# Kernel optimization log

Hardware: AMD Instinct MI355X
Metric: run time of the kernel (lower is better)

The kernel has to match this reference:

```python
import math
import jax
import jax.numpy as jnp
from jax import lax

D_MODEL = 1024
BATCH = 2
SEQ = 8192
DEPTH = 2

GRID_W = 64
CTX_LEN = 256
HEAD_DIM = 64
BRANCH_WIDTH = D_MODEL // 2
N_BRANCH = 4
DIFF_HEADS = BRANCH_WIDTH // (2 * HEAD_DIM)
NA_HEADS = BRANCH_WIDTH // HEAD_DIM
NA_KH = 8
NA_KW = 16
GQA_Q_HEADS = BRANCH_WIDTH // HEAD_DIM
GQA_KV_HEADS = 2
SWA_Q_HEADS = BRANCH_WIDTH // HEAD_DIM
SWA_KV_HEADS = 2
SWA_WINDOW = 128
Q_BLOCK = 128
D_FF = ((8 * D_MODEL // 3 + 255) // 256) * 256
FFN_RES_WEIGHT = 0.5
ROPE_THETA = 10000.0
NORM_EPS = 1e-6
N_MOD = 9


def _segments():
    widths = [
        ("a_q", DIFF_HEADS * 2 * HEAD_DIM), ("a_k", DIFF_HEADS * 2 * HEAD_DIM), ("a_v", DIFF_HEADS * 2 * HEAD_DIM),
        ("b_q", NA_HEADS * HEAD_DIM), ("b_k", NA_HEADS * HEAD_DIM), ("b_v", NA_HEADS * HEAD_DIM),
        ("c_q", GQA_Q_HEADS * HEAD_DIM), ("c_k", GQA_KV_HEADS * HEAD_DIM), ("c_v", GQA_KV_HEADS * HEAD_DIM),
        ("d_q", SWA_Q_HEADS * HEAD_DIM), ("d_k", SWA_KV_HEADS * HEAD_DIM), ("d_v", SWA_KV_HEADS * HEAD_DIM),
    ] + [("gate%d" % i, D_MODEL) for i in range(N_BRANCH)]
    seg, off = {}, 0
    for name, w in widths:
        seg[name] = (off, off + w)
        off += w
    return seg, off


def rms_norm(x, g):
    xf = x.astype(jnp.float32)
    y = xf * lax.rsqrt(jnp.mean(jnp.square(xf), axis=-1, keepdims=True) + NORM_EPS)
    return (y * g.astype(jnp.float32)).astype(x.dtype)


def swiglu(u, wg, wu, wd):
    return (jax.nn.silu(u @ wg) * (u @ wu)) @ wd


def rope_2d_tables(n_tok):
    t = jnp.arange(n_tok, dtype=jnp.int32)
    row = (t // GRID_W).astype(jnp.float32)
    col = (t % GRID_W).astype(jnp.float32)
    n_freq = HEAD_DIM // 4
    inv_freq = ROPE_THETA ** (-jnp.arange(n_freq, dtype=jnp.float32) / n_freq)
    ang = jnp.stack([row[:, None] * inv_freq, col[:, None] * inv_freq], axis=1)
    return jnp.cos(ang), jnp.sin(ang)


def apply_rope_2d(x, cos, sin):
    xf = x.astype(jnp.float32).reshape(x.shape[:-1] + (2, 2, HEAD_DIM // 4))
    x1, x2 = xf[..., 0, :], xf[..., 1, :]
    out = jnp.stack([x1 * cos - x2 * sin, x2 * cos + x1 * sin], axis=-2)
    return out.reshape(x.shape).astype(x.dtype)


def _heads(t, n):
    b, s, _ = t.shape
    return t.reshape(b, s, n, -1).transpose(0, 2, 1, 3)


def _gqa_heads(t, n_kv):
    b, s, _ = t.shape
    return t.reshape(b, s, n_kv, -1, HEAD_DIM).transpose(0, 2, 3, 1, 4)


def _merge(t):
    b, h, s, d = t.shape
    return t.transpose(0, 2, 1, 3).reshape(b, s, h * d)


def _merge_gqa(t):
    b, n, g, s, d = t.shape
    return t.transpose(0, 3, 1, 2, 4).reshape(b, s, n * g * d)


def _diff_split(t):
    b, s, _ = t.shape
    t = t.reshape(b, s, DIFF_HEADS, 2, HEAD_DIM).transpose(3, 0, 2, 1, 4)
    return t[0], t[1]


def _to_blocks(t, axis):
    shp = t.shape
    t = t.reshape(shp[:axis] + (shp[axis] // Q_BLOCK, Q_BLOCK) + shp[axis + 1:])
    return jnp.moveaxis(t, axis, 0)


def _from_blocks(t, axis):
    t = jnp.moveaxis(t, 0, axis)
    shp = t.shape
    return t.reshape(shp[:axis] + (shp[axis] * shp[axis + 1],) + shp[axis + 2:])


def _diff_attend(q1, q2, k1, k2, v, lam):
    scale = HEAD_DIM ** -0.5
    s1 = jnp.einsum('bhqd,bhkd->bhqk', q1, k1).astype(jnp.float32) * scale
    s2 = jnp.einsum('bhqd,bhkd->bhqk', q2, k2).astype(jnp.float32) * scale
    a = jax.nn.softmax(s1, axis=-1) - lam * jax.nn.softmax(s2, axis=-1)
    return jnp.einsum('bhqk,bhkd->bhqd', a.astype(v.dtype), v)


def _mha(q, k, v):
    s = jnp.einsum('bhqd,bhkd->bhqk', q, k).astype(jnp.float32) * HEAD_DIM ** -0.5
    p = jax.nn.softmax(s, axis=-1).astype(v.dtype)
    return jnp.einsum('bhqk,bhkd->bhqd', p, v)


def _gqa_attend(q, k, v, sink_ng=None):
    s = jnp.einsum('bngqd,bnkd->bngqk', q, k).astype(jnp.float32) * HEAD_DIM ** -0.5
    if sink_ng is None:
        p = jax.nn.softmax(s, axis=-1)
    else:
        sk = jnp.broadcast_to(sink_ng[None, :, :, None, None], s.shape[:-1] + (1,))
        p = jax.nn.softmax(jnp.concatenate([s, sk], axis=-1), axis=-1)[..., :-1]
    return jnp.einsum('bngqk,bnkd->bngqd', p.astype(v.dtype), v)


def neighbourhood_attention(q, k, v, k_ctx, v_ctx, rel_bias):
    b, h, s, d = q.shape
    rows = s // GRID_W
    kh, kw = min(NA_KH, rows), min(NA_KW, GRID_W)
    scale = d ** -0.5
    qg = q.reshape(b, h, rows, GRID_W, d)
    kg = k.reshape(b, h, rows, GRID_W, d)
    vg = v.reshape(b, h, rows, GRID_W, d)
    r_idx = jnp.arange(rows, dtype=jnp.int32)
    row_start = jnp.clip(r_idx - kh // 2, 0, rows - kh)
    cq = jnp.arange(GRID_W, dtype=jnp.int32)
    col_idx = jnp.clip(cq - kw // 2, 0, GRID_W - kw)[:, None] + jnp.arange(kw, dtype=jnp.int32)
    col_bias_idx = col_idx - cq[:, None] + (NA_KW - 1)

    def one_row(args):
        q_row, r, r0 = args
        k_slab = lax.dynamic_slice_in_dim(kg, r0, kh, axis=2)
        v_slab = lax.dynamic_slice_in_dim(vg, r0, kh, axis=2)
        k_win = k_slab[:, :, :, col_idx]
        v_win = v_slab[:, :, :, col_idx]
        s_loc = jnp.einsum('bhqd,bhrqkd->bhqrk', q_row, k_win).astype(jnp.float32) * scale
        row_bias_idx = r0 + jnp.arange(kh, dtype=jnp.int32) - r + (NA_KH - 1)
        bias = rel_bias[:, row_bias_idx[None, :, None], col_bias_idx[:, None, :]]
        s_loc = (s_loc + bias.astype(jnp.float32)[None]).reshape(b, h, GRID_W, kh * kw)
        s_ctx = jnp.einsum('bhqd,bhcd->bhqc', q_row, k_ctx).astype(jnp.float32) * scale
        p = jax.nn.softmax(jnp.concatenate([s_loc, s_ctx], axis=-1), axis=-1).astype(v.dtype)
        p_loc = p[..., :kh * kw].reshape(b, h, GRID_W, kh, kw)
        return (jnp.einsum('bhqrk,bhrqkd->bhqd', p_loc, v_win)
                + jnp.einsum('bhqc,bhcd->bhqd', p[..., kh * kw:], v_ctx))

    out = lax.map(one_row, (jnp.moveaxis(qg, 2, 0), r_idx, row_start))
    return jnp.moveaxis(out, 0, 2).reshape(b, h, s, d)


def sliding_window_attention(q, k, v, k_ctx, v_ctx, sink_ng):
    b, n, g, s, d = q.shape
    nb = s // Q_BLOCK
    scale = d ** -0.5
    qb = q.reshape(b, n, g, nb, Q_BLOCK, d)

    def band(t):
        tp = jnp.pad(t.reshape(b, n, nb, Q_BLOCK, d), ((0, 0), (0, 0), (1, 1), (0, 0), (0, 0)))
        return jnp.concatenate([tp[:, :, :-2], tp[:, :, 1:-1], tp[:, :, 2:]], axis=3)

    kb, vb = band(k), band(v)
    qi = jnp.arange(Q_BLOCK, dtype=jnp.int32)
    kj = jnp.arange(3 * Q_BLOCK, dtype=jnp.int32)
    in_window = jnp.abs(kj[None, :] - Q_BLOCK - qi[:, None]) <= SWA_WINDOW
    kpos = (jnp.arange(nb, dtype=jnp.int32)[:, None] - 1) * Q_BLOCK + kj[None, :]
    mask = in_window[None] & ((kpos >= 0) & (kpos < s))[:, None, :]
    s_band = jnp.einsum('bngxqd,bnxkd->bngxqk', qb, kb).astype(jnp.float32) * scale
    s_band = jnp.where(mask, s_band, -jnp.inf)
    s_ctx = jnp.einsum('bngxqd,bncd->bngxqc', qb, k_ctx).astype(jnp.float32) * scale
    s_sink = jnp.broadcast_to(sink_ng[None, :, :, None, None, None], s_ctx.shape[:-1] + (1,))
    p = jax.nn.softmax(jnp.concatenate([s_band, s_ctx, s_sink], axis=-1), axis=-1).astype(v.dtype)
    nk, nc = 3 * Q_BLOCK, k_ctx.shape[2]
    o = (jnp.einsum('bngxqk,bnxkd->bngxqd', p[..., :nk], vb)
         + jnp.einsum('bngxqc,bncd->bngxqd', p[..., nk:nk + nc], v_ctx))
    return o.reshape(b, n, g, s, d)


def token_mixer(u_x, u_c, w_in, w_branch, w_out, diff_lambda, diff_subln, na_bias, qk_gain, sink,
                lam_init, cos, sin, need_ctx):
    seg, _ = _segments()

    def proj(u, name):
        a, bnd = seg[name]
        return u @ w_in[:, a:bnd]

    ys_x, ys_c = [], []

    dl = diff_lambda.astype(jnp.float32)
    lam = jnp.exp(jnp.sum(dl[0] * dl[1])) - jnp.exp(jnp.sum(dl[2] * dl[3])) + lam_init
    q1, q2 = _diff_split(proj(u_x, 'a_q'))
    k1, k2 = _diff_split(proj(u_x, 'a_k'))
    k1c, k2c = _diff_split(proj(u_c, 'a_k'))
    vac = _heads(proj(u_c, 'a_v'), DIFF_HEADS)
    q1, q2 = apply_rope_2d(q1, cos, sin), apply_rope_2d(q2, cos, sin)
    k1_all = jnp.concatenate([apply_rope_2d(k1, cos, sin), k1c], axis=2)
    k2_all = jnp.concatenate([apply_rope_2d(k2, cos, sin), k2c], axis=2)
    va_all = jnp.concatenate([_heads(proj(u_x, 'a_v'), DIFF_HEADS), vac], axis=2)
    o = lax.map(lambda qq: _diff_attend(qq[0], qq[1], k1_all, k2_all, va_all, lam),
                (_to_blocks(q1, 2), _to_blocks(q2, 2)))
    ys_x.append(_merge(rms_norm(_from_blocks(o, 2), diff_subln) * (1.0 - lam_init)))
    if need_ctx:
        q1c, q2c = _diff_split(proj(u_c, 'a_q'))
        oc = _diff_attend(q1c, q2c, k1c, k2c, vac, lam)
        ys_c.append(_merge(rms_norm(oc, diff_subln) * (1.0 - lam_init)))

    kbc = _heads(proj(u_c, 'b_k'), NA_HEADS)
    vbc = _heads(proj(u_c, 'b_v'), NA_HEADS)
    ob = neighbourhood_attention(_heads(proj(u_x, 'b_q'), NA_HEADS), _heads(proj(u_x, 'b_k'), NA_HEADS),
                                 _heads(proj(u_x, 'b_v'), NA_HEADS), kbc, vbc, na_bias)
    ys_x.append(_merge(ob))
    if need_ctx:
        ys_c.append(_merge(_mha(_heads(proj(u_c, 'b_q'), NA_HEADS), kbc, vbc)))

    qc_ = apply_rope_2d(rms_norm(_gqa_heads(proj(u_x, 'c_q'), GQA_KV_HEADS), qk_gain[0]), cos, sin)
    kc_ = apply_rope_2d(rms_norm(_heads(proj(u_x, 'c_k'), GQA_KV_HEADS), qk_gain[1]), cos, sin)
    kcc = rms_norm(_heads(proj(u_c, 'c_k'), GQA_KV_HEADS), qk_gain[1])
    vcc = _heads(proj(u_c, 'c_v'), GQA_KV_HEADS)
    kc_all = jnp.concatenate([kc_, kcc], axis=2)
    vc_all = jnp.concatenate([_heads(proj(u_x, 'c_v'), GQA_KV_HEADS), vcc], axis=2)
    oc_ = lax.map(lambda qb: _gqa_attend(qb, kc_all, vc_all), _to_blocks(qc_, 3))
    ys_x.append(_merge_gqa(_from_blocks(oc_, 3)))
    if need_ctx:
        qcc = rms_norm(_gqa_heads(proj(u_c, 'c_q'), GQA_KV_HEADS), qk_gain[0])
        ys_c.append(_merge_gqa(_gqa_attend(qcc, kcc, vcc)))

    sink_ng = sink.astype(jnp.float32).reshape(SWA_KV_HEADS, SWA_Q_HEADS // SWA_KV_HEADS)
# ... rest of the reference not shown
```

## Files before the change

### kernel.hip

```cpp
#include <hip/hip_runtime.h>
#include <hip/hip_cooperative_groups.h>
#include <cstdio>
namespace cg = cooperative_groups;

typedef unsigned short u16;
typedef short bf16x8 __attribute__((ext_vector_type(8)));
typedef short s16x4 __attribute__((ext_vector_type(4)));
typedef float f32x16 __attribute__((ext_vector_type(16)));
typedef float f32x2 __attribute__((ext_vector_type(2)));
typedef __bf16 bf16x2v __attribute__((ext_vector_type(2)));
typedef unsigned u32x4 __attribute__((ext_vector_type(4)));
typedef unsigned u32x2 __attribute__((ext_vector_type(2)));

#define DI __device__ __forceinline__

#ifndef MK_MULTI
#define MK_MULTI 0
#endif
#define REP_GEMM 1
#define REP_ATT 1
#define REP_SYNC 1
#define REP_INIT 1
#define REP_ROW0 1

// ... 132 lines not shown
  float* sm = sm0 + half * 8320;
  const int j0 = jbase + 2 * half, j1 = jbase + 2 * half + 1;
  const int r = tid >> 4, c4 = tid & 15;
  const bool two = j1 >= 0;
  const ConvJob a = convert_job(p, l, j0);
  const ConvJob b = convert_job(p, l, two ? j1 : j0);
  float4 va[4], vb[4];
#pragma unroll
  for (int i = 0; i < 4; ++i) va[i] = *(const float4*)(a.src + (size_t)(a.k0 + r + 16 * i) * a.N + a.n0 + c4 * 4);
  if (two) {
#pragma unroll
    for (int i = 0; i < 4; ++i) vb[i] = *(const float4*)(b.src + (size_t)(b.k0 + r + 16 * i) * b.N + b.n0 + c4 * 4);
  }
#pragma unroll
  for (int i = 0; i < 4; ++i) {
    float* d = sm + (r + 16 * i) * 65 + c4 * 4;
    d[0] = va[i].x; d[1] = va[i].y; d[2] = va[i].z; d[3] = va[i].w;
  }
  if (two) {
#pragma unroll
    for (int i = 0; i < 4; ++i) {
      float* d = sm + 4160 + (r + 16 * i) * 65 + c4 * 4;
      d[0] = vb[i].x; d[1] = vb[i].y; d[2] = vb[i].z; d[3] = vb[i].w;
    }
  }
  __syncthreads();
#pragma unroll
  for (int t = 0; t < 2; ++t) {
    if (t == 1 && !two) break;
    const ConvJob& c = t ? b : a;
    const float* st = sm + t * 4160;
#pragma unroll
    for (int i = 0; i < 2; ++i) {
      const int n = (tid >> 3) + 32 * i, k8 = tid & 7;
      u32x4 o;
#pragma unroll
      for (int j = 0; j < 4; ++j) o[j] = pack2(st[(k8 * 8 + 2 * j) * 65 + n], st[(k8 * 8 + 2 * j + 1) * 65 + n]);
      const int nn = mapcol(c.mode, c.n0 + n);
      *(u32x4*)(c.dst + (size_t)nn * c.ldd + c.k0 + k8 * 8) = o;
    }
  }
  __syncthreads();
}

DI void phase_init(const Params& p, char* smem) {
  if (blockIdx.x == 0 && threadIdx.x == 0) {
    float* lam = (float*)(p.ws + OFF_MISC + 64);
    for (int l = 0; l < 2; ++l) {
      const float* dl = p.diff_lambda + l * 256;
      float s01 = 0.f, s23 = 0.f;
      for (int i = 0; i < 64; ++i) { s01 += dl[i] * dl[64 + i]; s23 += dl[128 + i] * dl[192 + i]; }
      const float lam_init = 0.8f - 0.6f * expf(-0.3f * (float)l);
      lam[l] = expf(s01) - expf(s23) + lam_init;
    }
  }
  for (int it = blockIdx.x; it < 288; it += gridDim.x) modgemv_item(p, it, (float*)smem);
  for (int it = blockIdx.x; it < 1792; it += gridDim.x) convert_pair(p, 0, 4 * it, (float*)smem);
}

DI void rowpass(const Params& p, int l, int mode) {
  const int tid = opaque_tid();
  const int lane = tid & 63;
  const int wv = blockIdx.x * 8 + (tid >> 6), nw = gridDim.x * 8;
  const float* MOD = (const float*)(p.ws + OFF_MOD);
  const u16* T = (const u16*)(p.ws + OFF_T);
  u16* U = (u16*)(p.ws + OFF_U);
  float* HC = (float*)(p.ws + OFF_HC);
  int gpost = 0, gidx = 0, gpre = 0, sh = 0; float coef = 0.f;
  if (mode == 0) { gpre = 0; sh = 0; }
  else if (mode == 1) { gpost = 1; gidx = 2; coef = 0.5f; gpre = 2; sh = 3; }
  else if (mode == 2) { gpost = 3; gidx = 5; coef = 1.0f; gpre = 4; sh = 6; }
  else { gpost = 5; gidx = 8; coef = 0.5f; gpre = 0; sh = 0; }
  const int ln = (mode == 3) ? l + 1 : l;
  const bool has_u = ln < 2;
  const int nrows = (l == 1 && mode >= 2) ? ML : MT;
  for (int row = wv; row < nrows; row += nw) {
    const bool lat = row < ML;
    const int vi = lat ? (row >> 13) : 2;
    float* hp = lat ? p.out + (size_t)row * 1024 : HC + (size_t)(row - ML) * 1024;
    float4 h[4];
    if (mode == 0) {
      const float* sp = lat ? p.x + (size_t)row * 1024 : p.ctx + (size_t)(row - ML) * 1024;
#pragma unroll
      for (int i = 0; i < 4; ++i) h[i] = *(const float4*)(sp + 4 * lane + 256 * i);
    } else {
      float4 t[4];
      const u16* tp = T + (size_t)row * 1024;
      const float* hsrc = (l == 0 && mode == 1) ? (lat ? p.x + (size_t)row * 1024 : p.ctx + (size_t)(row - ML) * 1024) : (const float*)hp;
      float ss = 0.f;
#pragma unroll
      for (int i = 0; i < 4; ++i) {
        h[i] = *(const float4*)(hsrc + 4 * lane + 256 * i);
        const u32x2 tv = *(const u32x2*)(tp + 4 * lane + 256 * i);
        t[i] = make_float4(__uint_as_float(tv[0] << 16), __uint_as_float(tv[0] & 0xffff0000u),
                           __uint_as_float(tv[1] << 16), __uint_as_float(tv[1] & 0xffff0000u));
        ss += t[i].x * t[i].x + t[i].y * t[i].y + t[i].z * t[i].z + t[i].w * t[i].w;
      }
      ss = wave_sum(ss);
      const float rstd = rsqrtf(ss * (1.f / 1024.f) + EPSN) * coef;
      const float* gate = MOD + (size_t)(l * 3 + vi) * 9216 + gidx * 1024;
      const float* gp = p.norm_gain + (size_t)(l * 6 + gpost) * 1024;
#pragma unroll
      for (int i = 0; i < 4; ++i) {
        const float4 ga = *(const float4*)(gate + 4 * lane + 256 * i);
        const float4 gg = *(const float4*)(gp + 4 * lane + 256 * i);
        h[i].x += ga.x * (t[i].x * rstd * gg.x);
        h[i].y += ga.y * (t[i].y * rstd * gg.y);
        h[i].z += ga.z * (t[i].z * rstd * gg.z);
        h[i].w += ga.w * (t[i].w * rstd * gg.w);
        *(float4*)(hp + 4 * lane + 256 * i) = h[i];
      }
    }
    if (has_u) {
      float ss = 0.f;
#pragma unroll
      for (int i = 0; i < 4; ++i) ss += h[i].x * h[i].x + h[i].y * h[i].y + h[i].z * h[i].z + h[i].w * h[i].w;
      ss = wave_sum(ss);
      const float rstd = rsqrtf(ss * (1.f / 1024.f) + EPSN);
      const float* modn = MOD + (size_t)(ln * 3 + vi) * 9216;
      const float* gq = p.norm_gain + (size_t)(ln * 6 + gpre) * 1024;
#pragma unroll
      for (int i = 0; i < 4; ++i) {
        const int cidx = 4 * lane + 256 * i;
        const float4 gg = *(const float4*)(gq + cidx);
        const float4 sf = *(const float4*)(modn + sh * 1024 + cidx);
        const float4 sc = *(const float4*)(modn + (sh + 1) * 1024 + cidx);
        const float u0 = h[i].x * rstd * gg.x * (1.f + sc.x) + sf.x;
        const float u1 = h[i].y * rstd * gg.y * (1.f + sc.y) + sf.y;
        const float u2 = h[i].z * rstd * gg.z * (1.f + sc.z) + sf.z;
        const float u3 = h[i].w * rstd * gg.w * (1.f + sc.w) + sf.w;
        u32x2 o = {pack2(u0, u1), pack2(u2, u3)};
        *(u32x2*)(U + (size_t)row * 1024 + cidx) = o;
      }
    }
  }
}

#define LAS __attribute__((address_space(3)))
#define GLDS_SO(base_, voff_, l_) { const unsigned la_ = __builtin_amdgcn_readfirstlane((unsigned)(size_t)((LAS char*)(l_))); unsigned keep_; \
    asm volatile("s_mov_b32 %0, m0\n\ts_mov_b32 m0, %3\n\ts_nop 0\n\tglobal_load_lds_dwordx4 %1, %2\n\ts_mov_b32 m0, %0" \
                 : "=&s"(keep_) : "v"(voff_), "s"(base_), "s"(la_) : "memory"); }
DI void glds16(const void* g, char* l) {
  const unsigned la = __builtin_amdgcn_readfirstlane((unsigned)(size_t)((LAS char*)l));
  unsigned keep;
  asm volatile("s_mov_b32 %0, m0\n\ts_mov_b32 m0, %2\n\ts_nop 0\n\tglobal_load_lds_dwordx4 %1, off\n\ts_mov_b32 m0, %0"
               : "=&s"(keep) : "v"(g), "s"(la) : "memory");
}

template <int NBW, bool TR = false>
DI void gemm_mainloop(const u16* __restrict__ A, int lda, const u16* __restrict__ BT, int ldb, int K,
                      f32x16 (&acc)[4][NBW], char* smem, const int tid) {
  const int lane = tid & 63, w = tid >> 6;
  const int wm = w >> 2, wn = w & 3, h = lane >> 5, r31 = lane & 31;
  constexpr int BST = 16384 * NBW;
  char* sA = smem;
  char* sB = smem + 65536;
  const int lr = tid >> 3;
  const int lc = (tid & 7) ^ ((tid >> 4) & 7);
  const u16* ga = A + (size_t)lr * lda + lc * 8;
  const int lrb = TR ? ((lr & ~31) + 16 * ((lr >> 2) & 1) + (lr & 3) + 4 * ((lr & 31) >> 3)) : lr;
  const u16* gb = BT + (size_t)lrb * ldb + lc * 8;
  char* wA = sA + tid * 16;
  char* wB = sB + tid * 16;
  const int sx = (r31 >> 1) & 7;
  const int aoff = (wm * 128 + r31) * 128;
  const int boff = (wn * 32 * NBW + r31) * 128;
#pragma unroll
  for (int i = 0; i < 4; ++i) glds16(ga + (size_t)(64 * i) * lda, wA + i * 8192);
#pragma unroll
  for (int i = 0; i < 2 * NBW; ++i) glds16(gb + (size_t)(64 * i) * ldb, wB + i * 8192);
  asm volatile("s_waitcnt vmcnt(0)" ::: "memory");
  __syncthreads();
  const int nk = K >> 6;
  for (int kt = 0; kt < nk; ++kt) {
    const int cur = kt & 1;
    if (kt + 1 < nk) {
#pragma unroll
      for (int i = 0; i < 4; ++i) glds16(ga + (size_t)(64 * i) * lda + (kt + 1) * 64, wA + (cur ^ 1) * 32768 + i * 8192);
#pragma unroll
      for (int i = 0; i < 2 * NBW; ++i) glds16(gb + (size_t)(64 * i) * ldb + (kt + 1) * 64, wB + (cur ^ 1) * BST + i * 8192);
    }
    const char* cA = sA + cur * 32768;
    const char* cB = sB + cur * BST;
    bf16x8 aa[2][4], bb[2][NBW];
    {
      const int co = (h ^ sx) << 4;
#pragma unroll
      for (int mb = 0; mb < 4; ++mb) aa[0][mb] = *(const bf16x8*)(cA + aoff + mb * 4096 + co);
#pragma unroll
      for (int nb = 0; nb < NBW; ++nb) bb[0][nb] = *(const bf16x8*)(cB + boff + nb * 4096 + co);
    }
#pragma unroll
    for (int ks = 0; ks < 4; ++ks) {
      if (ks < 3) {
        const int co = ((2 * (ks + 1) + h) ^ sx) << 4;
#pragma unroll
        for (int mb = 0; mb < 4; ++mb) aa[(ks + 1) & 1][mb] = *(const bf16x8*)(cA + aoff + mb * 4096 + co);
#pragma unroll
        for (int nb = 0; nb < NBW; ++nb) bb[(ks + 1) & 1][nb] = *(const bf16x8*)(cB + boff + nb * 4096 + co);
      }
#pragma unroll
      for (int mb = 0; mb < 4; ++mb)
#pragma unroll
        for (int nb = 0; nb < NBW; ++nb)
          acc[mb][nb] = TR ? mfma32(bb[ks & 1][nb], aa[ks & 1][mb], acc[mb][nb]) : mfma32(aa[ks & 1][mb], bb[ks & 1][nb], acc[mb][nb]);
      __builtin_amdgcn_sched_barrier(0);
    }
    asm volatile("s_waitcnt vmcnt(0) lgkmcnt(0)" ::: "memory");
    __builtin_amdgcn_s_barrier();
    asm volatile("" ::: "memory");
  }
}

DI void gemm_mainloop8(const u16* __restrict__ A, const u16* __restrict__ nA, int lda, const u16* __restrict__ BT, const u16* __restrict__ nBT, int ldb, int K,
                       f32x16 (&acc)[4][2], char* smem, const int tid_, const bool first, const bool last) {
  int tid = tid_;
  asm volatile("" : "+v"(tid));
  const int lane = tid & 63, w = tid >> 6;
  const int wr = w >> 2, wc = w & 3, h = lane >> 5, r31 = lane & 31;
  const int srow = tid >> 3;
  const int scol = ((tid & 7) ^ ((tid >> 4) & 7)) * 8;
  const unsigned oA = (unsigned)(srow * lda + scol) * 2u;
  const int rho = srow & 31;
  const int brow0 = (srow >> 5) * 64 + 16 * ((rho >> 2) & 1) + (rho & 3) + 4 * (rho >> 3);
  const unsigned oB = (unsigned)(brow0 * ldb + scol) * 2u;
  const unsigned ldaB = (unsigned)lda * 2u, ldbB = (unsigned)ldb * 2u;
  char* wdst = smem + __builtin_amdgcn_readfirstlane(w) * 1024;
  const int sx = (r31 >> 1) & 7;
  const int aoff = (wr * 64 + r31) * 128;
  const int boff = (wc * 32 + r31) * 128;
#define SA_(b, hf) (smem + ((b) * 2 + (hf)) * 16384)
#define SB_(b, hf) (smem + 65536 + ((b) * 2 + (hf)) * 16384)
#define STAGE_A(b, hf, kt) { const bool nx_ = (kt) >= nt; const u16* pa_ = nx_ ? nA : A; \
    const unsigned o_ = oA + (unsigned)((hf) * 128) * ldaB + (unsigned)(nx_ ? (kt) - nt : (kt)) * 128u; char* d_ = wdst + ((b) * 2 + (hf)) * 16384; \
    GLDS_SO(pa_, o_, d_); const unsigned o2_ = o_ + 64u * ldaB; GLDS_SO(pa_, o2_, d_ + 8192); }
#define STAGE_B(b, hf, kt) { const bool nx_ = (kt) >= nt; const u16* pb_ = nx_ ? nBT : BT; \
    const unsigned o_ = oB + (unsigned)((hf) * 32) * ldbB + (unsigned)(nx_ ? (kt) - nt : (kt)) * 128u; char* d_ = wdst + 65536 + ((b) * 2 + (hf)) * 16384; \
    GLDS_SO(pb_, o_, d_); const unsigned o2_ = o_ + 128u * ldbB; GLDS_SO(pb_, o2_, d_ + 8192); }
#define LDA_(dst, b, hf) _Pragma("unroll") for (int mb_ = 0; mb_ < 2; ++mb_) _Pragma("unroll") for (int ks_ = 0; ks_ < 4; ++ks_) \
    dst[mb_][ks_] = *(const bf16x8*)(SA_(b, hf) + aoff + mb_ * 4096 + (((2 * ks_ + h) ^ sx) << 4));
#define LDB_(dst, b, hf) _Pragma("unroll") for (int ks_ = 0; ks_ < 4; ++ks_) \
    dst[ks_] = *(const bf16x8*)(SB_(b, hf) + boff + (((2 * ks_ + h) ^ sx) << 4));
#define MMA_(ai, bj, At_, Bt_) { __builtin_amdgcn_s_setprio(1); \
    _Pragma("unroll") for (int mb_ = 0; mb_ < 2; ++mb_) _Pragma("unroll") for (int ks_ = 0; ks_ < 4; ++ks_) \
      acc[(ai) * 2 + mb_][bj] = mfma32(Bt_[ks_], At_[mb_][ks_], acc[(ai) * 2 + mb_][bj]); \
    __builtin_amdgcn_s_setprio(0); }
#define WAIT_V(n) asm volatile("s_waitcnt vmcnt(" #n ")" ::: "memory")
#define WAIT_L(n) asm volatile("s_waitcnt lgkmcnt(" #n ")" ::: "memory")
#define BAR __builtin_amdgcn_s_barrier()
#define SCHED __builtin_amdgcn_sched_barrier(0)
  bf16x8 At[2][4], B0[4], B1[4];
  const int nt = K >> 6;
  if (first) {
    STAGE_B(0, 0, 0); STAGE_A(0, 0, 0);
    STAGE_B(0, 1, 0); STAGE_A(0, 1, 0);
    if (wr == 1) BAR;
    WAIT_V(4); BAR;
    STAGE_B(1, 0, 1); STAGE_A(1, 0, 1); STAGE_B(1, 1, 1);
    WAIT_V(6); BAR;
  }
  for (int t = 0; t < nt; t += 2) {
    LDB_(B0, 0, 0); SCHED; LDA_(At, 0, 0); STAGE_A(1, 1, t + 1);
    WAIT_L(8); BAR; WAIT_L(0); MMA_(0, 0, At, B0); BAR; SCHED;
    LDB_(B1, 0, 1); STAGE_B(0, 0, t + 2);
    BAR; WAIT_L(0); MMA_(0, 1, At, B1); BAR;
    LDA_(At, 0, 1); STAGE_A(0, 0, t + 2);
    BAR; WAIT_L(0); MMA_(1, 0, At, B0); BAR; SCHED;
    STAGE_B(0, 1, t + 2);
    WAIT_V(6); BAR; MMA_(1, 1, At, B1); BAR;
    LDB_(B0, 1, 0); SCHED; LDA_(At, 1, 0); STAGE_A(0, 1, t + 2);
    WAIT_L(8); BAR; WAIT_L(0); MMA_(0, 0, At, B0); BAR; SCHED;
    LDB_(B1, 1, 1); STAGE_B(1, 0, t + 3);
    BAR; WAIT_L(0); MMA_(0, 1, At, B1); BAR;
    LDA_(At, 1, 1); STAGE_A(1, 0, t + 3);
    BAR; WAIT_L(0); MMA_(1, 0, At, B0); BAR; SCHED;
    STAGE_B(1, 1, t + 3);
    WAIT_V(6); BAR; MMA_(1, 1, At, B1); BAR;
  }
  if (last) {
    WAIT_V(0);
    if (wr == 0) BAR;
    __syncthreads();
  }
#undef SA_
#undef SB_
#undef STAGE_A
#undef STAGE_B
#undef LDA_
#undef LDB_
#undef MMA_
#undef WAIT_V
#undef WAIT_L
#undef BAR
#undef SCHED
}

DI bool tile_at(int it, int ntm, int ntn, int& tm, int& tn) {
  const int nloc = gridDim.x >> 3;
  const int L = (it * 8 + (blockIdx.x & 7)) * nloc + (blockIdx.x >> 3);
  if (L >= ntm * ntn) return false;
  const int full = ntn >> 2, pw = ntm * 4;
  int pnl, within, wd;
  if (L < full * pw) { pnl = L / pw; within = L - pnl * pw; wd = 4; }
  else { pnl = full; within = L - full * pw; wd = ntn - full * 4; }
  tm = within / wd;
  tn = pnl * 4 + within - tm * wd;
  return true;
}

template <int RB, int RS>
DI void flush_tile(const char* smem, char* gout, size_t ld_bytes, const int tid_) {
  constexpr int CPR = RB / 16;
  constexpr int PT = 256 * CPR / 512;
  int tid = tid_;
  asm volatile("" : "+v"(tid));
  __syncthreads();
#pragma unroll
  for (int i = 0; i < PT; ++i) {
    const int q = i * 512 + tid;
    const int row = q / CPR, c = q % CPR;
    const u32x4 v = *(const u32x4*)(smem + row * RS + c * 16);
    *(u32x4*)(gout + (size_t)row * ld_bytes + c * 16) = v;
  }
  __syncthreads();
}

#define ZERO_ACC(a, NBW_) _Pragma("unroll") for (int _m = 0; _m < 4; ++_m) _Pragma("unroll") for (int _n = 0; _n < NBW_; ++_n) _Pragma("unroll") for (int _i = 0; _i < 16; ++_i) a[_m][_n][_i] = 0.f;

template <int EPI, int KK>
DI void gemm_phase(const Params& p, int l, const u16* __restrict__ A, const u16* __restrict__ BT, int ntm, int ntn, char* smem) {
  constexpr int lda = KK, ldb = KK, K = KK;
  const int tid = opaque_tid(), lane = tid & 63, w = tid >> 6;
  const int wm = w >> 2, wn = w & 3, h = lane >> 5, r31 = lane & 31;
#define ROWOFF(mb_) ((((mb_) >> 1) * 128) + (((mb_) & 1) * 32))
  const bool split_ctx = (EPI == 0) && (ntm == MT / 256) && (gridDim.x >= 16);
  if (split_ctx) ntm = ML / 256;
  const int lrow0 = wm * 128 + 4 * h;
  bool first = true;
  for (int it = 0;; ++it) {
    int tm, tn;
    if (!tile_at(it, ntm, ntn, tm, tn)) break;
    const int m0 = tm * 256, n0 = tn * 256;
    const u16* cA = A + (size_t)m0 * lda;
    const u16* cB = BT + (size_t)n0 * ldb;
    const u16* nA = cA; const u16* nB = cB;
    bool last = true;
    {
      int tm2, tn2;
      if (tile_at(it + 1, ntm, ntn, tm2, tn2)) { nA = A + (size_t)tm2 * 256 * lda; nB = BT + (size_t)tn2 * 256 * ldb; last = false; }
    }
    f32x16 acc[4][2];
    ZERO_ACC(acc, 2);
    gemm_mainloop8(cA, nA, lda, cB, nB, ldb, K, acc, smem, tid, first, last);
    first = false;
    int te = tid;
    asm volatile("" : "+v"(te));
    const int lane = te & 63, w = te >> 6, wm = w >> 2, wn = w & 3, h = lane >> 5, r31 = lane & 31;
    const int lrow = wm * 64 + r31;
    const int c0 = n0 + wn * 64;
    if (EPI == 0) {
      char* gout = p.ws + OFF_T + ((size_t)(m0 + lrow) * 1024 + c0 + 16 * h) * 2;
#pragma unroll
      for (int mbx = 0; mbx < 4; ++mbx)
#pragma unroll
        for (int nb = 0; nb < 2; ++nb) {
          u32x4 lo, hi;
#pragma unroll
          for (int j = 0; j < 4; ++j) { lo[j] = pack2(acc[mbx][nb][2 * j], acc[mbx][nb][2 * j + 1]); hi[j] = pack2(acc[mbx][nb][8 + 2 * j], acc[mbx][nb][9 + 2 * j]); }
          char* g = gout + (size_t)ROWOFF(mbx) * 2048 + nb * 64;
          *(u32x4*)g = lo; *(u32x4*)(g + 16) = hi;
        }
    } else if (EPI == 1) {
      char* gout = p.ws + OFF_P + ((size_t)(m0 + lrow) * DFF + (n0 >> 1) + wn * 32 + 16 * h) * 2;
#pragma unroll
      for (int mbx = 0; mbx < 4; ++mbx) {
        f32x16 o;
#pragma unroll
        for (int i = 0; i < 16; ++i) {
          const float g = acc[mbx][0][i], u = acc[mbx][1][i];
          o[i] = g * __builtin_amdgcn_rcpf(1.f + __expf(-g)) * u;
        }
        u32x4 lo, hi;
#pragma unroll
        for (int j = 0; j < 4; ++j) { lo[j] = pack2(o[2 * j], o[2 * j + 1]); hi[j] = pack2(o[8 + 2 * j], o[9 + 2 * j]); }
        char* g = gout + (size_t)ROWOFF(mbx) * (DFF * 2);
        *(u32x4*)g = lo; *(u32x4*)(g + 16) = hi;
      }
    } else if (EPI == 2) {
      char* gout = p.ws + OFF_P + ((size_t)(m0 + lrow) * NGATE + c0 + 16 * h) * 2;
#pragma unroll
      for (int mbx = 0; mbx < 4; ++mbx)
#pragma unroll
        for (int nb = 0; nb < 2; ++nb) {
          f32x16 o;
#pragma unroll
          for (int i = 0; i < 16; ++i) o[i] = __builtin_amdgcn_rcpf(1.f + __expf(-acc[mbx][nb][i]));
          u32x4 lo, hi;
#pragma unroll
          for (int j = 0; j < 4; ++j) { lo[j] = pack2(o[2 * j], o[2 * j + 1]); hi[j] = pack2(o[8 + 2 * j], o[9 + 2 * j]); }
          char* g = gout + (size_t)ROWOFF(mbx) * (NGATE * 2) + nb * 64;
          *(u32x4*)g = lo; *(u32x4*)(g + 16) = hi;
        }
    } else {
      const int unit = c0 >> 6;
      bool rope = false, scale = false; int norm = -1;
      if (unit < 8) { rope = true; scale = true; }
      else if (unit < 16) { rope = true; }
      else if (unit < 24) { }
      else if (unit < 32) { scale = true; }
      else if (unit < 48) { }
      else if (unit < 56) { norm = 0; rope = true; scale = true; }
      else if (unit < 58) { norm = 1; rope = true; }
      else if (unit < 60) { }
      else if (unit < 68) { rope = true; scale = true; }
      else if (unit < 70) { rope = true; }
      const float qs = scale ? 0.125f * LOG2E : 1.f;
      char* gout = p.ws + OFF_P + ((size_t)(m0 + lrow) * NQKV + c0 + 16 * h) * 2;
#pragma unroll
      for (int mbx = 0; mbx < 4; ++mbx) {
        f32x16 x1 = acc[mbx][0], x2 = acc[mbx][1];
        if (norm >= 0) {
          const float* gain = p.qk_norm + (size_t)(l * 2 + norm) * 64 + h * 32;
          float ss = 0.f;
#pragma unroll
          for (int i = 0; i < 16; ++i) ss += x1[i] * x1[i] + x2[i] * x2[i];
          ss += __shfl_xor(ss, 32);
          const float rstd = rsqrtf(ss * (1.f / 64.f) + EPSN);
#pragma unroll
          for (int i = 0; i < 16; ++i) { x1[i] *= rstd * gain[i]; x2[i] *= rstd * gain[16 + i]; }
        }
        if (rope) {
          const int row = m0 + ROWOFF(mbx) + lrow;
          const bool lat = row < ML;
          const int t = row & 8191;
          const float pos = (float)(h ? (t & 63) : (t >> 6));
#pragma unroll
          for (int i = 0; i < 16; ++i) {
            const float ang = pos * exp2f(-(float)i * (13.287712379549449f / 16.f));
            const float cs = lat ? __cosf(ang) : 1.f, sn = lat ? __sinf(ang) : 0.f;
            const float a1 = x1[i], a2 = x2[i];
            x1[i] = a1 * cs - a2 * sn;
            x2[i] = a2 * cs + a1 * sn;
          }
        }
        u32x4 lo, hi;
        char* g = gout + (size_t)ROWOFF(mbx) * (NQKV * 2);
#pragma unroll
        for (int j = 0; j < 4; ++j) { lo[j] = pack2(x1[2 * j] * qs, x1[2 * j + 1] * qs); hi[j] = pack2(x1[8 + 2 * j] * qs, x1[9 + 2 * j] * qs); }
        *(u32x4*)g = lo; *(u32x4*)(g + 16) = hi;
#pragma unroll
        for (int j = 0; j < 4; ++j) { lo[j] = pack2(x2[2 * j] * qs, x2[2 * j + 1] * qs); hi[j] = pack2(x2[8 + 2 * j] * qs, x2[9 + 2 * j] * qs); }
        *(u32x4*)(g + 64) = lo; *(u32x4*)(g + 80) = hi;
      }
    }
  }
  if (EPI == 0) {
    if (split_ctx && blockIdx.x < 16) {
      const int m0 = ML + (blockIdx.x >> 3) * 256, n0 = (blockIdx.x & 7) * 128;
      f32x16 acc1[4][1];
      ZERO_ACC(acc1, 1);
      gemm_mainloop<1>(A + (size_t)m0 * lda, lda, BT + (size_t)n0 * ldb, ldb, K, acc1, smem, tid);
#pragma unroll
      for (int mb = 0; mb < 4; ++mb)
#pragma unroll
        for (int i = 0; i < 16; ++i) {
          const int lrow = lrow0 + mb * 32 + (i & 3) + 8 * (i >> 2);
          *(u16*)(smem + lrow * 272 + (wn * 32 + r31) * 2) = f2bf(acc1[mb][0][i]);
        }
      flush_tile<256, 272>(smem, p.ws + OFF_T + ((size_t)m0 * 1024 + n0) * 2, 1024 * 2, tid);
    }
  }
}

DI void branch_phase(const Params& p, int ntm, char* smem) {
  const int tid = opaque_tid();
  const u16* YS = (const u16*)(p.ws + OFF_T);
  const u16* WB = (const u16*)(p.ws + OFF_WB);
  const u16* G = (const u16*)(p.ws + OFF_P);
  u16* ACC = (u16*)(p.ws + OFF_U);
  for (int it = 0;; ++it) {
    int tm, tn;
    if (!tile_at(it, ntm, 8, tm, tn)) break;
    const int m0 = tm * 256, n0 = tn * 128;
    f32x16 tot[4];
#pragma unroll
    for (int mb = 0; mb < 4; ++mb)
#pragma unroll
      for (int i = 0; i < 16; ++i) tot[mb][i] = 0.f;
    for (int br = 0; br < 4; ++br) {
      int te = tid;
      asm volatile("" : "+v"(te));
      const int lane = te & 63, w = te >> 6, wm = w >> 2, wn = w & 3, h = lane >> 5, r31 = lane & 31;
      const u16* gp = G + (size_t)(m0 + wm * 128 + r31) * NGATE + br * 1024 + n0 + wn * 32 + 16 * h;
      u32x4 gq[4][2];
#pragma unroll
      for (int mb = 0; mb < 4; ++mb) {
        gq[mb][0] = *(const u32x4*)(gp + (size_t)(mb * 32) * NGATE);
        gq[mb][1] = *(const u32x4*)(gp + (size_t)(mb * 32) * NGATE + 8);
      }
      f32x16 acc[4][1];
      ZERO_ACC(acc, 1);
      gemm_mainloop<1, true>(YS + (size_t)m0 * 2048 + br * 512, 2048, WB + (size_t)br * 1024 * 512 + (size_t)n0 * 512, 512, 512, acc, smem, tid);
#pragma unroll
      for (int mb = 0; mb < 4; ++mb)
#pragma unroll
        for (int j = 0; j < 8; ++j) {
          const unsigned u = j < 4 ? gq[mb][0][j & 3] : gq[mb][1][j & 3];
          tot[mb][2 * j] += __uint_as_float(u << 16) * acc[mb][0][2 * j];
          tot[mb][2 * j + 1] += __uint_as_float(u & 0xffff0000u) * acc[mb][0][2 * j + 1];
        }
    }
    {
      int te = tid;
      asm volatile("" : "+v"(te));
      const int lane = te & 63, w = te >> 6, wm = w >> 2, wn = w & 3, h = lane >> 5, r31 = lane & 31;
      u16* op = ACC + (size_t)(m0 + wm * 128 + r31) * 1024 + n0 + wn * 32 + 16 * h;
#pragma unroll
      for (int mb = 0; mb < 4; ++mb) {
        u32x4 lo, hi;
#pragma unroll
        for (int j = 0; j < 4; ++j) { lo[j] = pack2(tot[mb][2 * j], tot[mb][2 * j + 1]); hi[j] = pack2(tot[mb][8 + 2 * j], tot[mb][9 + 2 * j]); }
        *(u32x4*)(op + (size_t)(mb * 32) * 1024) = lo;
        *(u32x4*)(op + (size_t)(mb * 32) * 1024 + 8) = hi;
      }
    }
  }
}

DI s16x4 tr_read(const char* a) {
  return __builtin_amdgcn_ds_read_tr16_b64_v4i16((s16x4 __attribute__((address_space(3)))*)(a));
}

template <int DV>
DI void attn_pass(const u16* __restrict__ P, int mode, int qrow0, int qcol, int kcol, int vcol,
                  int lat_row0, int nlat, int ctx_row0, int mq0, int mq1, int krlo,
                  const float* __restrict__ nab, float sink_l2, bool has_sink,
                  f32x16 (&O)[DV / 32], char* smem, const int tid) {
// ... 440 lines not shown
```

Baseline: 4.979 ms.

## Switch persistent GEMM mainloop to 16x16x32 MFMA with remapped LDS layout

```diff
diff --git a/kernel.hip b/kernel.hip
--- a/kernel.hip
+++ b/kernel.hip
@@ -238,15 +238,14 @@
     if (mode == 0) {
       const float* sp = lat ? p.x + (size_t)row * 1024 : p.ctx + (size_t)(row - ML) * 1024;
 #pragma unroll
-      for (int i = 0; i < 4; ++i) h[i] = *(const float4*)(sp + 4 * lane + 256 * i);
+      for (int i = 0; i < 4; ++i) { h[i] = *(const float4*)(sp + 4 * lane + 256 * i); *(float4*)(hp + 4 * lane + 256 * i) = h[i]; }
     } else {
       float4 t[4];
       const u16* tp = T + (size_t)row * 1024;
-      const float* hsrc = (l == 0 && mode == 1) ? (lat ? p.x + (size_t)row * 1024 : p.ctx + (size_t)(row - ML) * 1024) : (const float*)hp;
       float ss = 0.f;
 #pragma unroll
       for (int i = 0; i < 4; ++i) {
-        h[i] = *(const float4*)(hsrc + 4 * lane + 256 * i);
+        h[i] = *(const float4*)(hp + 4 * lane + 256 * i);
         const u32x2 tv = *(const u32x2*)(tp + 4 * lane + 256 * i);
         t[i] = make_float4(__uint_as_float(tv[0] << 16), __uint_as_float(tv[0] & 0xffff0000u),
                            __uint_as_float(tv[1] << 16), __uint_as_float(tv[1] & 0xffff0000u));
@@ -368,8 +367,10 @@
   }
 }
 
+typedef float f32x4v __attribute__((ext_vector_type(4)));
+DI f32x4v mfma16(bf16x8 a, bf16x8 b, f32x4v c) { return __builtin_amdgcn_mfma_f32_16x16x32_bf16(a, b, c, 0, 0, 0); }
 DI void gemm_mainloop8(const u16* __restrict__ A, const u16* __restrict__ nA, int lda, const u16* __restrict__ BT, const u16* __restrict__ nBT, int ldb, int K,
-                       f32x16 (&acc)[4][2], char* smem, const int tid_, const bool first, const bool last) {
+                       f32x4v (&acc)[4][2][4], char* smem, const int tid_, const bool first, const bool last) {
   int tid = tid_;
   asm volatile("" : "+v"(tid));
   const int lane = tid & 63, w = tid >> 6;
@@ -378,13 +379,14 @@
   const int scol = ((tid & 7) ^ ((tid >> 4) & 7)) * 8;
   const unsigned oA = (unsigned)(srow * lda + scol) * 2u;
   const int rho = srow & 31;
-  const int brow0 = (srow >> 5) * 64 + 16 * ((rho >> 2) & 1) + (rho & 3) + 4 * (rho >> 3);
+  const int brow0 = (srow >> 5) * 64 + 8 * ((rho & 15) >> 2) + 4 * (rho >> 4) + (rho & 3);
   const unsigned oB = (unsigned)(brow0 * ldb + scol) * 2u;
   const unsigned ldaB = (unsigned)lda * 2u, ldbB = (unsigned)ldb * 2u;
   char* wdst = smem + __builtin_amdgcn_readfirstlane(w) * 1024;
-  const int sx = (r31 >> 1) & 7;
-  const int aoff = (wr * 64 + r31) * 128;
-  const int boff = (wc * 32 + r31) * 128;
+  const int m16 = lane & 15, g4 = lane >> 4;
+  const int sx = (m16 >> 1) & 7;
+  const int aoff = (wr * 64 + m16) * 128;
+  const int boff = (wc * 32 + m16) * 128;
 #define SA_(b, hf) (smem + ((b) * 2 + (hf)) * 16384)
 #define SB_(b, hf) (smem + 65536 + ((b) * 2 + (hf)) * 16384)
 #define STAGE_A(b, hf, kt) { const bool nx_ = (kt) >= nt; const u16* pa_ = nx_ ? nA : A; \
@@ -393,19 +395,19 @@
 #define STAGE_B(b, hf, kt) { const bool nx_ = (kt) >= nt; const u16* pb_ = nx_ ? nBT : BT; \
     const unsigned o_ = oB + (unsigned)((hf) * 32) * ldbB + (unsigned)(nx_ ? (kt) - nt : (kt)) * 128u; char* d_ = wdst + 65536 + ((b) * 2 + (hf)) * 16384; \
     GLDS_SO(pb_, o_, d_); const unsigned o2_ = o_ + 128u * ldbB; GLDS_SO(pb_, o2_, d_ + 8192); }
-#define LDA_(dst, b, hf) _Pragma("unroll") for (int mb_ = 0; mb_ < 2; ++mb_) _Pragma("unroll") for (int ks_ = 0; ks_ < 4; ++ks_) \
-    dst[mb_][ks_] = *(const bf16x8*)(SA_(b, hf) + aoff + mb_ * 4096 + (((2 * ks_ + h) ^ sx) << 4));
-#define LDB_(dst, b, hf) _Pragma("unroll") for (int ks_ = 0; ks_ < 4; ++ks_) \
-    dst[ks_] = *(const bf16x8*)(SB_(b, hf) + boff + (((2 * ks_ + h) ^ sx) << 4));
+#define LDA_(dst, b, hf) _Pragma("unroll") for (int mq_ = 0; mq_ < 4; ++mq_) _Pragma("unroll") for (int kk_ = 0; kk_ < 2; ++kk_) \
+    dst[mq_][kk_] = *(const bf16x8*)(SA_(b, hf) + aoff + mq_ * 2048 + (((4 * kk_ + g4) ^ sx) << 4));
+#define LDB_(dst, b, hf) _Pragma("unroll") for (int nq_ = 0; nq_ < 2; ++nq_) _Pragma("unroll") for (int kk_ = 0; kk_ < 2; ++kk_) \
+    dst[nq_][kk_] = *(const bf16x8*)(SB_(b, hf) + boff + nq_ * 2048 + (((4 * kk_ + g4) ^ sx) << 4));
 #define MMA_(ai, bj, At_, Bt_) { __builtin_amdgcn_s_setprio(1); \
-    _Pragma("unroll") for (int mb_ = 0; mb_ < 2; ++mb_) _Pragma("unroll") for (int ks_ = 0; ks_ < 4; ++ks_) \
-      acc[(ai) * 2 + mb_][bj] = mfma32(Bt_[ks_], At_[mb_][ks_], acc[(ai) * 2 + mb_][bj]); \
+    _Pragma("unroll") for (int mq_ = 0; mq_ < 4; ++mq_) _Pragma("unroll") for (int nq_ = 0; nq_ < 2; ++nq_) _Pragma("unroll") for (int kk_ = 0; kk_ < 2; ++kk_) \
+      acc[(ai) * 2 + (mq_ >> 1)][bj][(mq_ & 1) * 2 + nq_] = mfma16(Bt_[nq_][kk_], At_[mq_][kk_], acc[(ai) * 2 + (mq_ >> 1)][bj][(mq_ & 1) * 2 + nq_]); \
     __builtin_amdgcn_s_setprio(0); }
 #define WAIT_V(n) asm volatile("s_waitcnt vmcnt(" #n ")" ::: "memory")
 #define WAIT_L(n) asm volatile("s_waitcnt lgkmcnt(" #n ")" ::: "memory")
 #define BAR __builtin_amdgcn_s_barrier()
 #define SCHED __builtin_amdgcn_sched_barrier(0)
-  bf16x8 At[2][4], B0[4], B1[4];
+  bf16x8 At[4][2], B0[2][2], B1[2][2];
   const int nt = K >> 6;
   if (first) {
     STAGE_B(0, 0, 0); STAGE_A(0, 0, 0);
@@ -505,58 +507,61 @@
       int tm2, tn2;
       if (tile_at(it + 1, ntm, ntn, tm2, tn2)) { nA = A + (size_t)tm2 * 256 * lda; nB = BT + (size_t)tn2 * 256 * ldb; last = false; }
     }
-    f32x16 acc[4][2];
-    ZERO_ACC(acc, 2);
+    f32x4v acc[4][2][4];
+#pragma unroll
+    for (int a_ = 0; a_ < 4; ++a_)
+#pragma unroll
+      for (int b_ = 0; b_ < 2; ++b_)
+#pragma unroll
+        for (int q_ = 0; q_ < 4; ++q_) acc[a_][b_][q_] = f32x4v{0.f, 0.f, 0.f, 0.f};
     gemm_mainloop8(cA, nA, lda, cB, nB, ldb, K, acc, smem, tid, first, last);
     first = false;
     int te = tid;
     asm volatile("" : "+v"(te));
-    const int lane = te & 63, w = te >> 6, wm = w >> 2, wn = w & 3, h = lane >> 5, r31 = lane & 31;
-    const int lrow = wm * 64 + r31;
+    const int lane = te & 63, w = te >> 6, wm = w >> 2, wn = w & 3, m16 = lane & 15, g = lane >> 4;
+    const int lrow = wm * 64 + m16;
     const int c0 = n0 + wn * 64;
+#define PACK8(q0_, q1_) u32x4{pack2((q0_)[0], (q0_)[1]), pack2((q0_)[2], (q0_)[3]), pack2((q1_)[0], (q1_)[1]), pack2((q1_)[2], (q1_)[3])}
     if (EPI == 0) {
-      char* gout = p.ws + OFF_T + ((size_t)(m0 + lrow) * 1024 + c0 + 16 * h) * 2;
+      char* gout = p.ws + OFF_T + ((size_t)(m0 + lrow) * 1024 + c0 + 8 * g) * 2;
 #pragma unroll
       for (int mbx = 0; mbx < 4; ++mbx)
 #pragma unroll
-        for (int nb = 0; nb < 2; ++nb) {
-          u32x4 lo, hi;
-#pragma unroll
-          for (int j = 0; j < 4; ++j) { lo[j] = pack2(acc[mbx][nb][2 * j], acc[mbx][nb][2 * j + 1]); hi[j] = pack2(acc[mbx][nb][8 + 2 * j], acc[mbx][nb][9 + 2 * j]); }
-          char* g = gout + (size_t)ROWOFF(mbx) * 2048 + nb * 64;
-          *(u32x4*)g = lo; *(u32x4*)(g + 16) = hi;
+        for (int nb = 0; nb < 2; ++nb)
+#pragma unroll
+          for (int mblk = 0; mblk < 2; ++mblk)
+            *(u32x4*)(gout + (size_t)(ROWOFF(mbx) + mblk * 16) * 2048 + nb * 64) = PACK8(acc[mbx][nb][mblk * 2], acc[mbx][nb][mblk * 2 + 1]);
+    } else if (EPI == 1) {
+      char* gout = p.ws + OFF_P + ((size_t)(m0 + lrow) * DFF + (n0 >> 1) + wn * 32 + 8 * g) * 2;
+#pragma unroll
+      for (int mbx = 0; mbx < 4; ++mbx)
+#pragma unroll
+        for (int mblk = 0; mblk < 2; ++mblk) {
+          f32x4v o[2];
+#pragma unroll
+          for (int nblk = 0; nblk < 2; ++nblk)
+#pragma unroll
+            for (int r = 0; r < 4; ++r) {
+              const float gt = acc[mbx][0][mblk * 2 + nblk][r], up = acc[mbx][1][mblk * 2 + nblk][r];
+              o[nblk][r] = gt * __builtin_amdgcn_rcpf(1.f + __expf(-gt)) * up;
+            }
+          *(u32x4*)(gout + (size_t)(ROWOFF(mbx) + mblk * 16) * (DFF * 2)) = PACK8(o[0], o[1]);
         }
-    } else if (EPI == 1) {
-      char* gout = p.ws + OFF_P + ((size_t)(m0 + lrow) * DFF + (n0 >> 1) + wn * 32 + 16 * h) * 2;
-#pragma unroll
-      for (int mbx = 0; mbx < 4; ++mbx) {
-        f32x16 o;
-#pragma unroll
-        for (int i = 0; i < 16; ++i) {
-          const float g = acc[mbx][0][i], u = acc[mbx][1][i];
-          o[i] = g * __builtin_amdgcn_rcpf(1.f + __expf(-g)) * u;
-        }
-        u32x4 lo, hi;
-#pragma unroll
-        for (int j = 0; j < 4; ++j) { lo[j] = pack2(o[2 * j], o[2 * j + 1]); hi[j] = pack2(o[8 + 2 * j], o[9 + 2 * j]); }
-        char* g = gout + (size_t)ROWOFF(mbx) * (DFF * 2);
-        *(u32x4*)g = lo; *(u32x4*)(g + 16) = hi;
-      }
     } else if (EPI == 2) {
-      char* gout = p.ws + OFF_P + ((size_t)(m0 + lrow) * NGATE + c0 + 16 * h) * 2;
+      char* gout = p.ws + OFF_P + ((size_t)(m0 + lrow) * NGATE + c0 + 8 * g) * 2;
 #pragma unroll
       for (int mbx = 0; mbx < 4; ++mbx)
 #pragma unroll
-        for (int nb = 0; nb < 2; ++nb) {
-          f32x16 o;
-#pragma unroll
-          for (int i = 0; i < 16; ++i) o[i] = __builtin_amdgcn_rcpf(1.f + __expf(-acc[mbx][nb][i]));
-          u32x4 lo, hi;
-#pragma unroll
-          for (int j = 0; j < 4; ++j) { lo[j] = pack2(o[2 * j], o[2 * j + 1]); hi[j] = pack2(o[8 + 2 * j], o[9 + 2 * j]); }
-          char* g = gout + (size_t)ROWOFF(mbx) * (NGATE * 2) + nb * 64;
-          *(u32x4*)g = lo; *(u32x4*)(g + 16) = hi;
-        }
+        for (int nb = 0; nb < 2; ++nb)
+#pragma unroll
+          for (int mblk = 0; mblk < 2; ++mblk) {
+            f32x4v o[2];
+#pragma unroll
+            for (int nblk = 0; nblk < 2; ++nblk)
+#pragma unroll
+              for (int r = 0; r < 4; ++r) o[nblk][r] = __builtin_amdgcn_rcpf(1.f + __expf(-acc[mbx][nb][mblk * 2 + nblk][r]));
+            *(u32x4*)(gout + (size_t)(ROWOFF(mbx) + mblk * 16) * (NGATE * 2) + nb * 64) = PACK8(o[0], o[1]);
+          }
     } else {
       const int unit = c0 >> 6;
       bool rope = false, scale = false; int norm = -1;
@@ -571,44 +576,56 @@
       else if (unit < 68) { rope = true; scale = true; }
       else if (unit < 70) { rope = true; }
       const float qs = scale ? 0.125f * LOG2E : 1.f;
-      char* gout = p.ws + OFF_P + ((size_t)(m0 + lrow) * NQKV + c0 + 16 * h) * 2;
-#pragma unroll
-      for (int mbx = 0; mbx < 4; ++mbx) {
-        f32x16 x1 = acc[mbx][0], x2 = acc[mbx][1];
-        if (norm >= 0) {
-          const float* gain = p.qk_norm + (size_t)(l * 2 + norm) * 64 + h * 32;
-          float ss = 0.f;
-#pragma unroll
-          for (int i = 0; i < 16; ++i) ss += x1[i] * x1[i] + x2[i] * x2[i];
-          ss += __shfl_xor(ss, 32);
-          const float rstd = rsqrtf(ss * (1.f / 64.f) + EPSN);
-#pragma unroll
-          for (int i = 0; i < 16; ++i) { x1[i] *= rstd * gain[i]; x2[i] *= rstd * gain[16 + i]; }
+      const int axis = g >> 1, fb = (g & 1) * 8;
+      const float fscale = exp2f(-(float)fb * (13.287712379549449f / 16.f));
+      char* gout = p.ws + OFF_P + ((size_t)(m0 + lrow) * NQKV + c0 + 8 * g) * 2;
+#pragma unroll
+      for (int mbx = 0; mbx < 4; ++mbx)
+#pragma unroll
+        for (int mblk = 0; mblk < 2; ++mblk) {
+          f32x4v x1[2] = {acc[mbx][0][mblk * 2], acc[mbx][0][mblk * 2 + 1]};
+          f32x4v x2[2] = {acc[mbx][1][mblk * 2], acc[mbx][1][mblk * 2 + 1]};
+          if (norm >= 0) {
+            const float* gain = p.qk_norm + (size_t)(l * 2 + norm) * 64 + axis * 32 + fb;
+            float ss = 0.f;
+#pragma unroll
+            for (int nblk = 0; nblk < 2; ++nblk)
+#pragma unroll
+              for (int r = 0; r < 4; ++r) ss += x1[nblk][r] * x1[nblk][r] + x2[nblk][r] * x2[nblk][r];
+            ss += __shfl_xor(ss, 16);
+            ss += __shfl_xor(ss, 32);
+            const float rstd = rsqrtf(ss * (1.f / 64.f) + EPSN);
+#pragma unroll
+            for (int nblk = 0; nblk < 2; ++nblk)
+#pragma unroll
+              for (int r = 0; r < 4; ++r) { x1[nblk][r] *= rstd * gain[nblk * 4 + r]; x2[nblk][r] *= rstd * gain[16 + nblk * 4 + r]; }
+          }
+          if (rope) {
+            const int row = m0 + ROWOFF(mbx) + mblk * 16 + lrow;
+            const bool lat = row < ML;
+            const int t = row & 8191;
+            const float pos = (float)(axis ? (t & 63) : (t >> 6)) * fscale;
+#pragma unroll
+            for (int nblk = 0; nblk < 2; ++nblk)
+#pragma unroll
+              for (int r = 0; r < 4; ++r) {
+                const float ang = pos * exp2f(-(float)(nblk * 4 + r) * (13.287712379549449f / 16.f));
+                const float cs = lat ? __cosf(ang) : 1.f, sn = lat ? __sinf(ang) : 0.f;
+                const float a1 = x1[nblk][r], a2 = x2[nblk][r];
+                x1[nblk][r] = a1 * cs - a2 * sn;
+                x2[nblk][r] = a2 * cs + a1 * sn;
+              }
+          }
+#pragma unroll
+          for (int nblk = 0; nblk < 2; ++nblk)
+#pragma unroll
+            for (int r = 0; r < 4; ++r) { x1[nblk][r] *= qs; x2[nblk][r] *= qs; }
+          char* gp = gout + (size_t)(ROWOFF(mbx) + mblk * 16) * (NQKV * 2);
+          *(u32x4*)gp = PACK8(x1[0], x1[1]);
+          *(u32x4*)(gp + 64) = PACK8(x2[0], x2[1]);
         }
-        if (rope) {
-          const int row = m0 + ROWOFF(mbx) + lrow;
-          const bool lat = row < ML;
-          const int t = row & 8191;
-          const float pos = (float)(h ? (t & 63) : (t >> 6));
-#pragma unroll
-          for (int i = 0; i < 16; ++i) {
-            const float ang = pos * exp2f(-(float)i * (13.287712379549449f / 16.f));
-            const float cs = lat ? __cosf(ang) : 1.f, sn = lat ? __sinf(ang) : 0.f;
-            const float a1 = x1[i], a2 = x2[i];
-            x1[i] = a1 * cs - a2 * sn;
-            x2[i] = a2 * cs + a1 * sn;
-          }
-        }
-        u32x4 lo, hi;
-        char* g = gout + (size_t)ROWOFF(mbx) * (NQKV * 2);
-#pragma unroll
-        for (int j = 0; j < 4; ++j) { lo[j] = pack2(x1[2 * j] * qs, x1[2 * j + 1] * qs); hi[j] = pack2(x1[8 + 2 * j] * qs, x1[9 + 2 * j] * qs); }
-        *(u32x4*)g = lo; *(u32x4*)(g + 16) = hi;
-#pragma unroll
-        for (int j = 0; j < 4; ++j) { lo[j] = pack2(x2[2 * j] * qs, x2[2 * j + 1] * qs); hi[j] = pack2(x2[8 + 2 * j] * qs, x2[9 + 2 * j] * qs); }
-        *(u32x4*)(g + 64) = lo; *(u32x4*)(g + 80) = hi;
-      }
-    }
+    }
+#undef PACK8
   }
   if (EPI == 0) {
     if (split_ctx && blockIdx.x < 16) {
```

Measured after the change: 4.870 ms. 1.02x faster.
